# Performance work log

Hardware: AMD Instinct MI355X
Metric: run time of the kernel (lower is better)

The kernel has to match this reference:

```python
import jax
import jax.numpy as jnp
from jax import lax


D_MODEL = 2048
BATCH = 1
SEQ = 8192
DEPTH = 2

CTX_LEN = 256
GRID_W = 64
Q_BLOCK = 128
ROPE_BASE = 10000.0
EPS = 1e-6
N_BRANCH = 4
BRANCH_W = 1024
CONV_W = 1024
CONV_K = 3
GQA_HEADS = 8
GQA_KV_HEADS = 2
GQA_GROUP = GQA_HEADS // GQA_KV_HEADS
GQA_HEAD_DIM = 128
GQA_KV_W = GQA_KV_HEADS * GQA_HEAD_DIM
MLA_HEADS = 8
MLA_Q_RANK = 512
MLA_KV_RANK = 512
MLA_NOPE = 128
MLA_ROPE = 64
MLA_V = 128
SGU_W = 1024
SGU_GROUPS = 8
SGU_CHUNK = 128
D_FF = 4 * D_MODEL

KV_COLS = 2 * GQA_KV_W + MLA_KV_RANK + MLA_ROPE
Q_COLS = GQA_HEADS * GQA_HEAD_DIM + MLA_Q_RANK
A_COLS = 3 * CONV_W
D_COLS = 2 * SGU_W
G_COLS = N_BRANCH * D_MODEL
IN_COLS = KV_COLS + Q_COLS + A_COLS + D_COLS + G_COLS
IN_SPLITS = (KV_COLS, KV_COLS + Q_COLS, KV_COLS + Q_COLS + A_COLS, KV_COLS + Q_COLS + A_COLS + D_COLS)
KV_SPLITS = (GQA_KV_W, 2 * GQA_KV_W, 2 * GQA_KV_W + MLA_KV_RANK)
Q_SPLITS = (GQA_HEADS * GQA_HEAD_DIM,)


def rms_norm(x, g):
    xf = x.astype(jnp.float32)
    y = xf * lax.rsqrt(jnp.mean(xf * xf, axis=-1, keepdims=True) + EPS)
    return (y * g.astype(jnp.float32)).astype(x.dtype)


def layer_norm(x, g, b):
    xf = x.astype(jnp.float32)
    mu = jnp.mean(xf, axis=-1, keepdims=True)
    xc = xf - mu
    y = xc * lax.rsqrt(jnp.mean(xc * xc, axis=-1, keepdims=True) + EPS)
    return (y * g.astype(jnp.float32) + b.astype(jnp.float32)).astype(x.dtype)


def modulate(x, g, shift, scale):
    return rms_norm(x, g) * (1 + scale) + shift


def adaln(cond, w, b):
    m = jax.nn.silu(cond) @ w + b
    if m.ndim == 2:
        m = m[:, None, :]
    return jnp.split(m, 6, axis=-1)


def axial_angles(n_tok, rot_dim):
    n_rows = n_tok // GRID_W
    row = jnp.repeat(jnp.arange(n_rows), GRID_W).astype(jnp.float32)
    col = jnp.tile(jnp.arange(GRID_W), n_rows).astype(jnp.float32)
    axis_dim = rot_dim // 2
    inv = ROPE_BASE ** (-jnp.arange(0, axis_dim, 2, dtype=jnp.float32) / axis_dim)
    return row[:, None] * inv, col[:, None] * inv


def rope_axis(x, ang):
    cos = jnp.cos(ang)[None, :, None, :].astype(x.dtype)
    sin = jnp.sin(ang)[None, :, None, :].astype(x.dtype)
    x1, x2 = jnp.split(x, 2, axis=-1)
    return jnp.concatenate([x1 * cos - x2 * sin, x1 * sin + x2 * cos], axis=-1)


def axial_rope(x, ang_row, ang_col):
    x_row, x_col = jnp.split(x, 2, axis=-1)
    return jnp.concatenate([rope_axis(x_row, ang_row), rope_axis(x_col, ang_col)], axis=-1)


def block_attention(q, k, v):
    B, S = q.shape[0], q.shape[1]
    n_blk = S // Q_BLOCK
    scale = q.shape[-1] ** -0.5
    qb = q.reshape((B, n_blk, Q_BLOCK) + q.shape[2:]).swapaxes(0, 1)

    def one_block(q_blk):
        s = jnp.einsum('bqhgd,bthd->bhgqt', q_blk, k).astype(jnp.float32) * scale
        p = jax.nn.softmax(s, axis=-1).astype(v.dtype)
        return jnp.einsum('bhgqt,bthe->bqhge', p, v)

    out = lax.map(one_block, qb)
    return out.swapaxes(0, 1).reshape((B, S) + out.shape[3:])


def short_conv(x, w):
    S = x.shape[1]
    pad = CONV_K // 2
    xp = jnp.pad(x, ((0, 0), (pad, pad), (0, 0)))
    out = xp[:, 0:S] * w[0]
    for tap in range(1, CONV_K):
        out = out + xp[:, tap:tap + S] * w[tap]
    return out


def spatial_gating(u, v, ln_g, ln_b, w_s, b_s):
    B, S, _ = v.shape
    n_chunk = S // SGU_CHUNK
    v = layer_norm(v, ln_g, ln_b)
    vc = v.reshape(B, n_chunk, SGU_CHUNK, SGU_GROUPS, SGU_W // SGU_GROUPS)
    mixed = jnp.einsum('gpq,bnqgc->bnpgc', w_s, vc) + b_s.T[:, :, None]
    return u * mixed.reshape(B, S, SGU_W)


def attn_kv(p_kv, lp, rope_b, rope_c):
    B, S, _ = p_kv.shape
    k_b, v_b, c_kv, k_r = jnp.split(p_kv, KV_SPLITS, axis=-1)
    k_b = rms_norm(k_b.reshape(B, S, GQA_KV_HEADS, GQA_HEAD_DIM), lp['k_norm_g'])
    v_b = v_b.reshape(B, S, GQA_KV_HEADS, GQA_HEAD_DIM)
    c_kv = rms_norm(c_kv, lp['mla_kv_norm_g'])
    kv = (c_kv @ lp['w_ukv']).reshape(B, S, MLA_HEADS, MLA_NOPE + MLA_V)
    k_nope, v_c = jnp.split(kv, (MLA_NOPE,), axis=-1)
    k_r = k_r[:, :, None, :]
    if rope_b is not None:
        k_b = axial_rope(k_b, *rope_b)
        k_r = axial_rope(k_r, *rope_c)
    k_c = jnp.concatenate([k_nope, jnp.broadcast_to(k_r, (B, S, MLA_HEADS, MLA_ROPE))], axis=-1)
    return k_b, v_b, k_c, v_c


def attn_q(p_q, lp, rope_b, rope_c):
    B, S, _ = p_q.shape
    q_b, c_q = jnp.split(p_q, Q_SPLITS, axis=-1)
    q_b = rms_norm(q_b.reshape(B, S, GQA_HEADS, GQA_HEAD_DIM), lp['q_norm_g'])
    c_q = rms_norm(c_q, lp['mla_q_norm_g'])
    q_c = (c_q @ lp['w_uq']).reshape(B, S, MLA_HEADS, MLA_NOPE + MLA_ROPE)
    q_nope, q_rope = jnp.split(q_c, (MLA_NOPE,), axis=-1)
    if rope_b is not None:
        q_b = axial_rope(q_b, *rope_b)
        q_rope = axial_rope(q_rope, *rope_c)
    q_b = q_b.reshape(B, S, GQA_KV_HEADS, GQA_GROUP, GQA_HEAD_DIM)
    q_c = jnp.concatenate([q_nope, q_rope], axis=-1)[:, :, :, None, :]
    return q_b, q_c


def token_mixer(h, lp, rope_b, rope_c, ctx_kv):
    B, S, _ = h.shape
    p = h @ lp['w_in']
    p_kv, p_q, p_a, p_d, p_g = jnp.split(p, IN_SPLITS, axis=-1)
    kv_self = attn_kv(p_kv, lp, rope_b, rope_c)
    if ctx_kv is None:
        k_b, v_b, k_c, v_c = kv_self
    else:
        k_b, v_b, k_c, v_c = [jnp.concatenate([kc, ks], axis=1) for kc, ks in zip(ctx_kv, kv_self)]
    q_b, q_c = attn_q(p_q, lp, rope_b, rope_c)
    y_b = block_attention(q_b, k_b, v_b).reshape(B, S, BRANCH_W)
    y_c = block_attention(q_c, k_c, v_c).reshape(B, S, BRANCH_W)
    gate_b, gate_c, x_a = jnp.split(p_a, 3, axis=-1)
    y_a = gate_b * short_conv(gate_c * x_a, lp['conv_w'])
    u, v = jnp.split(jax.nn.gelu(p_d), 2, axis=-1)
    y_d = spatial_gating(u, v, lp['sgu_ln_g'], lp['sgu_ln_b'], lp['sgu_w_s'], lp['sgu_b_s'])
    gates = jax.nn.sigmoid(p_g + lp['b_gate']).reshape(B, S, N_BRANCH, D_MODEL)
    ys = jnp.stack([y_a, y_b, y_c, y_d], axis=2)
    branch = jnp.einsum('bsie,ied->bsid', ys, lp['w_branch'])
    merged = jnp.sum(gates * branch, axis=2)
    return merged @ lp['w_out'], kv_self


def ffn(h, w1, w2):
    return jnp.square(jax.nn.relu(h @ w1)) @ w2


def setup_inputs(seed: int = 0) -> dict:
    key = jax.random.key(seed)
    ks = jax.random.split(key, 26)

    def nrm(i, shape, scale):
        return jax.random.normal(ks[i], shape, jnp.float32) * scale

    def gain(i, shape):
        return 1.0 + 0.02 * jax.random.normal(ks[i], shape, jnp.float32)

    L = DEPTH
    return {
        'x': nrm(0, (BATCH, SEQ, D_MODEL), 1.0),
        'c': nrm(1, (BATCH, D_MODEL), 1.0),
        'ctx': nrm(2, (BATCH, CTX_LEN, D_MODEL), 1.0),
        'c_ctx': nrm(3, (D_MODEL,), 1.0),
        'w_ada': nrm(4, (L, D_MODEL, 6 * D_MODEL), D_MODEL ** -0.5),
        'b_ada': nrm(5, (L, 6 * D_MODEL), 0.02),
        'norm_mix_g': gain(6, (L, D_MODEL)),
        'w_in': nrm(7, (L, D_MODEL, IN_COLS), D_MODEL ** -0.5),
        'b_gate': nrm(8, (L, G_COLS), 0.02),
        'conv_w': nrm(9, (L, CONV_K, CONV_W), CONV_K ** -0.5),
        'q_norm_g': gain(10, (L, GQA_HEAD_DIM)),
        'k_norm_g': gain(11, (L, GQA_HEAD_DIM)),
        'mla_q_norm_g': gain(12, (L, MLA_Q_RANK)),
        'mla_kv_norm_g': gain(13, (L, MLA_KV_RANK)),
        'w_uq': nrm(14, (L, MLA_Q_RANK, MLA_HEADS * (MLA_NOPE + MLA_ROPE)), MLA_Q_RANK ** -0.5),
        'w_ukv': nrm(15, (L, MLA_KV_RANK, MLA_HEADS * (MLA_NOPE + MLA_V)), MLA_KV_RANK ** -0.5),
        'sgu_ln_g': gain(16, (L, SGU_W)),
        'sgu_ln_b': nrm(17, (L, SGU_W), 0.02),
        'sgu_w_s': nrm(18, (L, SGU_GROUPS, SGU_CHUNK, SGU_CHUNK), SGU_CHUNK ** -0.5),
        'sgu_b_s': nrm(19, (L, SGU_GROUPS, SGU_CHUNK), 0.02),
        'w_branch': nrm(20, (L, N_BRANCH, BRANCH_W, D_MODEL), BRANCH_W ** -0.5),
        'w_out': nrm(21, (L, D_MODEL, D_MODEL), D_MODEL ** -0.5),
        'norm_ffn_g': gain(22, (L, D_MODEL)),
        'w_ff1': nrm(23, (L, D_MODEL, D_FF), D_MODEL ** -0.5),
        'w_ff2': nrm(24, (L, D_FF, D_MODEL), D_FF ** -0.5),
        'final_norm_g': gain(25, (D_MODEL,)),
    }


def reference(x, c, ctx, c_ctx, w_ada, b_ada, norm_mix_g, w_in, b_gate, conv_w, q_norm_g, k_norm_g,
              mla_q_norm_g, mla_kv_norm_g, w_uq, w_ukv, sgu_ln_g, sgu_ln_b, sgu_w_s, sgu_b_s,
              w_branch, w_out, norm_ffn_g, w_ff1, w_ff2, final_norm_g):
    S = x.shape[1]
    rope_b = axial_angles(S, GQA_HEAD_DIM)
    rope_c = axial_angles(S, MLA_ROPE)
    z = ctx
    for l in range(DEPTH):
        lp = {
            'w_in': w_in[l], 'b_gate': b_gate[l], 'conv_w': conv_w[l],
            'q_norm_g': q_norm_g[l], 'k_norm_g': k_norm_g[l],
            'mla_q_norm_g': mla_q_norm_g[l], 'mla_kv_norm_g': mla_kv_norm_g[l],
            'w_uq': w_uq[l], 'w_ukv': w_ukv[l],
            'sgu_ln_g': sgu_ln_g[l], 'sgu_ln_b': sgu_ln_b[l], 'sgu_w_s': sgu_w_s[l], 'sgu_b_s': sgu_b_s[l],
            'w_branch': w_branch[l], 'w_out': w_out[l],
        }
        sh1, sc1, g1, sh2, sc2, g2 = adaln(c, w_ada[l], b_ada[l])
        csh1, csc1, cg1, csh2, csc2, cg2 = adaln(c_ctx, w_ada[l], b_ada[l])
        hz = modulate(z, norm_mix_g[l], csh1, csc1)
        last = l == DEPTH - 1
        if last:
            ctx_kv = attn_kv(hz @ w_in[l][:, :KV_COLS], lp, None, None)
        else:
            mz, ctx_kv = token_mixer(hz, lp, None, None, None)
        hx = modulate(x, norm_mix_g[l], sh1, sc1)
        mx, _ = token_mixer(hx, lp, rope_b, rope_c, ctx_kv)
        x = x + g1 * mx
        x = x + g2 * ffn(modulate(x, norm_ffn_g[l], sh2, sc2), w_ff1[l], w_ff2[l])
        if not last:
            z = z + cg1 * mz
            z = z + cg2 * ffn(modulate(z, norm_ffn_g[l], csh2, csc2), w_ff1[l], w_ff2[l])
    return rms_norm(x, final_norm_g)
```

## Files before the change

kernel.hip:

```cpp
#include <hip/hip_runtime.h>
#include <hip/hip_cooperative_groups.h>
#include <cstdio>
#include <cstdint>
namespace cg = cooperative_groups;
#ifndef PHM
#define PHM 0xFFFF
#endif
#ifndef EN192
#define EN192 1
#endif
#ifndef EN128
#define EN128 1
#endif

#define LAS __attribute__((address_space(3)))
typedef unsigned short bf16_t;
typedef short bf16x8 __attribute__((ext_vector_type(8)));
typedef short s16x4 __attribute__((ext_vector_type(4)));
typedef float f32x4 __attribute__((ext_vector_type(4)));
typedef float f32x16 __attribute__((ext_vector_type(16)));
typedef unsigned u32x4 __attribute__((ext_vector_type(4)));
typedef unsigned u32x2 __attribute__((ext_vector_type(2)));

constexpr int DM = 2048, SEQ = 8192, CTXL = 256, TALL = SEQ + CTXL;
constexpr int NIN = 15936, NINP = 16128;
constexpr int P_KB = 0, P_VB = 256, P_CKV = 512, P_KR = 1024, P_QB = 1280, P_CQ = 2304, P_GB = 2816, P_GC = 3840, P_XA = 4864,
              P_U = 5888, P_V = 6912, P_G = 7936;
constexpr int DFF = 8192;
constexpr float EPS = 1e-6f;
constexpr int NWAVES = 8, NTHR = 512;

constexpr size_t MiB = 1u << 20;
constexpr size_t WS_MOD = 0;
constexpr size_t WS_TABB = 256 * 1024;
constexpr size_t WS_TABC = 320 * 1024;
constexpr size_t WS_STATS = 512 * 1024;
constexpr size_t WS_W0 = 1 * MiB, W_LSTRIDE = 155 * MiB;
constexpr size_t WO_IN = 0, WO_UQ = 63 * MiB, WO_UKV = WO_UQ + 3 * MiB / 2, WO_BR = WO_UKV + 2 * MiB, WO_OUT = WO_BR + 16 * MiB,
                 WO_F1 = WO_OUT + 8 * MiB, WO_F2 = WO_F1 + 32 * MiB, WO_SG = WO_F2 + 32 * MiB;
constexpr size_t WS_H = 311 * MiB, WS_P = 344 * MiB, WS_KB = 604 * MiB, WS_KR = 609 * MiB, WS_QB = 611 * MiB, WS_CKVN = 628 * MiB,
                 WS_CQN = 637 * MiB, WS_QC = 646 * MiB, WS_KVU = 671 * MiB, WS_YS = 704 * MiB, WS_MRG = 770 * MiB, WS_MG = 836 * MiB,
                 WS_XS = 869 * MiB, WS_ZSLAB = 935 * MiB, WS_END = 967 * MiB;
constexpr size_t YS_STRIDE = (size_t)TALL * 1024;
static_assert(WO_SG + 2 * 8 * 128 * 128 <= W_LSTRIDE, "weights map");

constexpr int LDS_BYTES = 132 * 1024;

__device__ __forceinline__ float bf2f(bf16_t v) { return __uint_as_float(((unsigned)v) << 16); }
__device__ __forceinline__ float bf2f_s(short v) { return __uint_as_float(((unsigned)(unsigned short)v) << 16); }
__device__ __forceinline__ unsigned f2bf(float f) { unsigned u = __float_as_uint(f); return (u + 0x7fffu + ((u >> 16) & 1u)) >> 16; }
__device__ __forceinline__ unsigned pk2(float lo, float hi) { return f2bf(lo) | (f2bf(hi) << 16); }
__device__ __forceinline__ unsigned cvt_pk_bf16(float lo, float hi) { unsigned r; asm volatile("v_cvt_pk_bf16_f32 %0, %1, %2" : "=v"(r) : "v"(lo), "v"(hi)); return r; }
__device__ __forceinline__ float wave_sum(float v) {
#pragma unroll
    for (int o = 1; o < 64; o <<= 1) v += __shfl_xor(v, o);
    return v;
}
__device__ __forceinline__ float half_sum(float v) {
#pragma unroll
    for (int o = 1; o < 32; o <<= 1) v += __shfl_xor(v, o);
    return v;
}

namespace pg8 {
constexpr int BM = 256, BK = 64, HALF = 128, HTB = HALF * BK * 2, STAGE_BYTES = 8 * HTB, NXCD = 8, WGM = 8;
__host__ __device__ __forceinline__ int lds_byte(int r, int c) { const int st = (r >> 4) * 2 + (c >> 5), rr = r & 15, cc = c & 31, ob = rr * 64 + cc * 2; return st * 1024 + (ob ^ (((ob >> 9) & 1) << 5)); }
__host__ __device__ __forceinline__ void stage_rc(int b, int& R, int& C) { const int st = b / 1024, sb = b % 1024, swz = sb ^ (((sb >> 9) & 1) << 5); R = (st >> 1) * 16 + swz / 64; C = (st & 1) * 32 + (swz % 64) / 2; }
__host__ __device__ __forceinline__ int perm32(int rho) { const int n = rho >> 4, i = rho & 15; return 8 * (i >> 2) + 4 * n + (i & 3); }
struct Unit { int pm, pn, z; };

struct SchedWide {
    const bf16_t* A; const bf16_t* Bt; int K, nM, nN, nwg, xpm, xn, G, c;
    __device__ bool next(int i, Unit& u) const {
        long L = (long)i * G + c;
        if (L < nwg) {
            int wgid = (int)L; { const int q = nwg / NXCD, r = nwg % NXCD, xcd = wgid % NXCD, off = wgid / NXCD; wgid = (xcd < r ? xcd * (q + 1) : r * (q + 1) + (xcd - r) * q) + off; }
            const int nig = WGM * nN, gid = wgid / nig, fm = gid * WGM, gsz = (nM - fm) < WGM ? (nM - fm) : WGM;
            u.pm = fm + ((wgid % nig) % gsz); u.pn = (wgid % nig) / gsz; u.z = 0; return true;
        }
        L -= nwg; if (L < xn) { u.pm = xpm; u.pn = (int)L; u.z = 0; return true; }
        return false;
    }
    __device__ __forceinline__ int nt(const Unit&) const { return K / BK; }
    __device__ __forceinline__ const char* aptr(const Unit& u) const { return (const char*)A + (size_t)u.pm * BM * K * 2; }
    __device__ __forceinline__ const char* bptr(const Unit& u) const { return (const char*)Bt + (size_t)u.pn * BM * K * 2; }
};
struct SchedNarrow {
    const bf16_t* A; const bf16_t* Bt; int K, nM, ntiles, G, c;
    __device__ bool next(int i, Unit& u) const { const int t = i * G + c; if (t >= ntiles) return false; u.pm = t % nM; u.pn = t / nM; u.z = 0; return true; }
// ... 364 lines not shown
    sr_[i].ks0 = *(const bf16x8*)(&K0[(long)((k0) + sr) * ldk0 + sc]); sr_[i].ks1 = *(const bf16x8*)(&K0[(long)((k0) + 32 + sr) * ldk0 + sc]); \
    if constexpr (DQ == 192) sr_[i].ks2 = *(const bf16x8*)(&K1[(long)((k0) + sr2) * ldk1 + sc2]); } while (0)
#define SWRITE(b, i) do { *(bf16x8*)(V_lds + (b) * SHM_V + vst0) = sr_[i].vs0;          \
    *(bf16x8*)(V_lds + (b) * SHM_V + vst1) = sr_[i].vs1; int kc = sc * 2;               \
    *(bf16x8*)(K_lds + (b) * SHM_K + kswz<DQ>(sr, kc)) = sr_[i].ks0;                       \
    *(bf16x8*)(K_lds + (b) * SHM_K + kswz<DQ>(32 + sr, kc)) = sr_[i].ks1;                  \
    if constexpr (DQ == 192) *(bf16x8*)(K_lds + (b) * SHM_K + kswz<DQ>(sr2, 256 + sc2 * 2)) = sr_[i].ks2; } while (0)
#define SWAIT() asm volatile("s_waitcnt vmcnt(0)" ::: "memory")
#define RESC(a) do { if (__any((a) < 1.f)) { if (hi == 0) al_l[r32] = (a); asm volatile("s_waitcnt lgkmcnt(0)" ::: "memory"); \
    _Pragma("unroll") for (int d = 0; d < 4; ++d) _Pragma("unroll") for (int r = 0; r < 16; ++r) o[d][r] *= al_l[crow(r, hi)]; } } while (0)
  f32x16 pA0, pA1, pB0, pB1; float mnA, mnB, alA, alB; bf16x8 pa0, pa1, pa2, pa3; const int NT = seq / KVBLK;
  SLOAD(0, 0); SWAIT(); SWRITE(0, 0); __syncthreads();
  qkt<DQ>(pA0, pA1, K_lds, qr, qx, kb); partialSM<DQ>(pA0, pA1, m_reg, mnA, alA);
  SLOAD(0, KVBLK);
  SWAIT(); SWRITE(1, 0); __syncthreads();
  for (int j = 1; j + 1 < NT; j += 2) {
    SBAR(); qkt<DQ>(pB0, pB1, K_lds + SHM_K, qr, qx, kb);
    finishSM(pA0, pA1, alA, l_reg, pa0, pa1, pa2, pa3); SBAR();
    SLOAD(0, (j + 1) * KVBLK); SBAR();
    pv_d0(o, vb0, pa0, pa1, pa2, pa3); partialSM<DQ>(pB0, pB1, m_reg, mnB, alB);
    __syncthreads(); SWAIT(); SWRITE(0, 0);
    RESC(alB); __syncthreads();
    SBAR(); qkt<DQ>(pA0, pA1, K_lds, qr, qx, kb);
    finishSM(pB0, pB1, alB, l_reg, pa0, pa1, pa2, pa3); SBAR();
    SLOAD(0, (j + 2) * KVBLK); SBAR();
    pv_d0(o, vb0 + (int)SHM_V, pa0, pa1, pa2, pa3); partialSM<DQ>(pA0, pA1, m_reg, mnA, alA);
    __syncthreads(); SWAIT(); SWRITE(1, 0);
    RESC(alA); __syncthreads();
  }
  SBAR(); qkt<DQ>(pB0, pB1, K_lds + SHM_K, qr, qx, kb);
  finishSM(pA0, pA1, alA, l_reg, pa0, pa1, pa2, pa3); SBAR();
  pv_d0(o, vb0, pa0, pa1, pa2, pa3); partialSM<DQ>(pB0, pB1, m_reg, mnB, alB);
  __syncthreads(); RESC(alB);
  finishSM(pB0, pB1, alB, l_reg, pa0, pa1, pa2, pa3); SBAR();
  pv_d0(o, vb0 + (int)SHM_V, pa0, pa1, pa2, pa3);
  if (hi == 0) li_l[r32] = l_reg; asm volatile("s_waitcnt lgkmcnt(0)" ::: "memory");
  float rli[16];
#pragma unroll
  for (int r = 0; r < 16; ++r) rli[r] = __builtin_amdgcn_rcpf(li_l[crow(r, hi)]);
  bf16_t* Ow = Ob + (long)(wid * QBLK) * ldo;
#pragma unroll
  for (int r = 0; r < 16; ++r) { int orow = crow(r, hi);
#pragma unroll
    for (int d0 = 0; d0 < 4; ++d0) Ow[(long)orow * ldo + d0 * 32 + r32] = (bf16_t)f2bf(o[d0][r] * rli[r]); }
  __syncthreads();
#undef SLOAD
#undef SWRITE
#undef SWAIT
#undef RESC
}
#undef SBAR
}

struct Params { const float* in[26]; float* out; unsigned char* ws; };
enum { I_X = 0, I_C, I_CTX, I_CCTX, I_WADA, I_BADA, I_NMIXG, I_WIN, I_BGATE, I_CONVW, I_QNG, I_KNG, I_MQNG, I_MKVNG, I_WUQ, I_WUKV, I_SLNG, I_SLNB,
       I_SWS, I_SBS, I_WBR, I_WOUT, I_NFFNG, I_WFF1, I_WFF2, I_FNG };

__device__ __forceinline__ void transpose_item(const float* W, int K, int N, bf16_t* WT, bool padmode, LAS float* scr, int item, int lane) {
    const int nblk = N / 64, kb = item / nblk, nb = item % nblk, k0 = 64 * kb, n0 = 64 * nb;
    const int lr = lane >> 4, lc = (lane & 15) * 4;
    f32x4 v[16];
#pragma unroll
    for (int i = 0; i < 16; ++i) v[i] = *(const f32x4*)(W + (size_t)(k0 + 4 * i + lr) * N + n0 + lc);
#pragma unroll
    for (int i = 0; i < 16; ++i) { LAS float* d = scr + (4 * i + lr) * 65 + lc; d[0] = v[i][0]; d[1] = v[i][1]; d[2] = v[i][2]; d[3] = v[i][3]; }
    asm volatile("s_waitcnt lgkmcnt(0)" ::: "memory");
    const int c = lane & 7; const int roff = (padmode && n0 >= 1088) ? 192 : 0;
#pragma unroll
    for (int j = 0; j < 8; ++j) { const int n = (lane >> 3) + 8 * j; const LAS float* s = scr + (8 * c) * 65 + n;
        u32x4 o; o.x = pk2(s[0 * 65], s[1 * 65]); o.y = pk2(s[2 * 65], s[3 * 65]); o.z = pk2(s[4 * 65], s[5 * 65]); o.w = pk2(s[6 * 65], s[7 * 65]);
        *(u32x4*)(WT + (size_t)(roff + n0 + n) * K + k0 + 8 * c) = o; }
    asm volatile("s_waitcnt lgkmcnt(0)" ::: "memory");
}

typedef const Params __attribute__((address_space(4))) KParams;
__global__ void __launch_bounds__(NTHR, 2) mega_fwd(Params p_arg) {
    extern __shared__ __attribute__((aligned(16))) unsigned char lds_raw[];
    cg::grid_group grid = cg::this_grid();
    LAS unsigned char* lds = (LAS unsigned char*)lds_raw;
    const int tid0 = threadIdx.x, wave = __builtin_amdgcn_readfirstlane(tid0 >> 6);
    const int G = gridDim.x;
#define PHASE_IDS() int tid = tid0; asm volatile("" : "+v"(tid)); const int lane = tid & 63; (void)lane
    const int NGW = G * NWAVES;
#define WS_PTRS() KParams* pk_ = (KParams*)__builtin_amdgcn_kernarg_segment_ptr(); asm volatile("" : "+s"(pk_)); KParams& p = *pk_;   \
    unsigned char* ws = p.ws; asm volatile("" : "+s"(ws)); int bx_ = blockIdx.x; asm volatile("" : "+s"(bx_)); const int bx = bx_, gw = bx * NWAVES + wave; (void)gw; \
    float* MOD = (float*)(ws + WS_MOD); float2* tabB = (float2*)(ws + WS_TABB); float2* tabC = (float2*)(ws + WS_TABC); float2* stats = (float2*)(ws + WS_STATS); \
    bf16_t* H = (bf16_t*)(ws + WS_H); bf16_t* P = (bf16_t*)(ws + WS_P); bf16_t* U = (bf16_t*)(ws + WS_P); \
    bf16_t* KB = (bf16_t*)(ws + WS_KB); bf16_t* KR = (bf16_t*)(ws + WS_KR); bf16_t* QB = (bf16_t*)(ws + WS_QB); \
    bf16_t* CKVN = (bf16_t*)(ws + WS_CKVN); bf16_t* CQN = (bf16_t*)(ws + WS_CQN); bf16_t* QC = (bf16_t*)(ws + WS_QC); bf16_t* KVU = (bf16_t*)(ws + WS_KVU); \
    bf16_t* YS = (bf16_t*)(ws + WS_YS); float* MRG = (float*)(ws + WS_MRG); bf16_t* MG = (bf16_t*)(ws + WS_MG); float* XS = (float*)(ws + WS_XS); float* ZSLAB = (float*)(ws + WS_ZSLAB); \
    (void)MOD; (void)tabB; (void)tabC; (void)stats; (void)H; (void)P; (void)U; (void)KB; (void)KR; (void)QB; (void)CKVN; (void)CQN; (void)QC; (void)KVU; (void)YS; (void)MRG; (void)MG; (void)XS; (void)ZSLAB
#define LAYER_PTRS() unsigned char* wl = ws + WS_W0 + l * W_LSTRIDE; \
    const bf16_t* Win_t = (const bf16_t*)(wl + WO_IN); const bf16_t* Wuq_t = (const bf16_t*)(wl + WO_UQ); const bf16_t* Wukv_t = (const bf16_t*)(wl + WO_UKV); \
    const bf16_t* Wbr_t = (const bf16_t*)(wl + WO_BR); const bf16_t* Wout_t = (const bf16_t*)(wl + WO_OUT); const bf16_t* W1_t = (const bf16_t*)(wl + WO_F1); \
    const bf16_t* W2_t = (const bf16_t*)(wl + WO_F2); const bf16_t* Wsg = (const bf16_t*)(wl + WO_SG); \
    const float* modx = MOD + (size_t)(l * 2 + 0) * 12288; const float* modz = MOD + (size_t)(l * 2 + 1) * 12288; \
    const float* xsrc = l0 ? p.in[I_X] : XS; const float* zsrc = l0 ? p.in[I_CTX] : XS + (size_t)SEQ * DM; \
    (void)Win_t; (void)Wuq_t; (void)Wukv_t; (void)Wbr_t; (void)Wout_t; (void)W1_t; (void)W2_t; (void)Wsg; (void)modx; (void)modz; (void)xsrc; (void)zsrc

#if (PHM & 1)
    {
        PHASE_IDS(); WS_PTRS();
#if (PHM & 4096)
        LAS float* sl = (LAS float*)lds;
        LAS float* red = (LAS float*)(lds + 16384);
        if (bx < 192) {
            for (int i = tid; i < 4096; i += NTHR) { const int cond = i >> 11, k = i & 2047; const float v = (cond ? p.in[I_CCTX] : p.in[I_C])[k]; sl[i] = v / (1.f + __expf(-v)); }
            __syncthreads();
        }
        for (int item = bx; item < 192; item += G) {
            typedef float f32x2 __attribute__((ext_vector_type(2)));
            const int l = item / 96, n0 = (item % 96) * 128;
            const float* wp = p.in[I_WADA] + (size_t)l * DM * 12288 + n0 + lane * 2;
            f32x2 a0 = (f32x2){0.f, 0.f}, a1 = a0;
#pragma unroll 16
            for (int kk = 0; kk < 256; ++kk) { const int k = wave * 256 + kk; const f32x2 wv = *(const f32x2*)(wp + (size_t)k * 12288); a0 += wv * sl[k]; a1 += wv * sl[2048 + k]; }
            *(LAS f32x2*)(red + (wave * 2 + 0) * 128 + lane * 2) = a0; *(LAS f32x2*)(red + (wave * 2 + 1) * 128 + lane * 2) = a1;
            __syncthreads();
            if (tid < 256) { const int cond = tid >> 7, col = tid & 127; float s = p.in[I_BADA][(size_t)l * 12288 + n0 + col];
#pragma unroll
              for (int w = 0; w < 8; ++w) s += red[(w * 2 + cond) * 128 + col];
              MOD[(size_t)(l * 2 + cond) * 12288 + n0 + col] = s; }
            __syncthreads();
        }
#endif
#if (PHM & 8192)
        for (int idx = bx * NTHR + tid; idx < 128 * 48; idx += G * NTHR) {
            const int pos = idx / 48, j = idx % 48;
            if (j < 32) { const float inv = powf(10000.0f, -(float)(2 * j) / 64.0f); const float ang = (float)pos * inv; tabB[pos * 32 + j] = make_float2(cosf(ang), sinf(ang)); }
            else { const int i = j - 32; const float inv = powf(10000.0f, -(float)(2 * i) / 32.0f); const float ang = (float)pos * inv; tabC[pos * 16 + i] = make_float2(cosf(ang), sinf(ang)); }
        }
#endif
#if (PHM & 16384)
        for (int idx = bx * NTHR + tid; idx < 2 * 131072 / 4; idx += G * NTHR) {
            const int l = idx / 32768, r = idx % 32768; const f32x4 v = *(const f32x4*)(p.in[I_SWS] + (size_t)idx * 4);
            u32x2 o; o.x = pk2(v[0], v[1]); o.y = pk2(v[2], v[3]);
            *(u32x2*)((bf16_t*)(ws + WS_W0 + l * W_LSTRIDE + WO_SG) + (size_t)r * 4) = o;
        }
#endif
        __syncthreads();
#if (PHM & 32768)
        LAS float* scr = (LAS float*)(lds + wave * 16640);
        constexpr int PER_L = 7968 + 192 + 256 + 2048 + 1024 + 4096 + 4096;
        for (int it = gw; it < 2 * PER_L; it += NGW) {
            const int l = it / PER_L; int r = it % PER_L; unsigned char* wl = ws + WS_W0 + l * W_LSTRIDE;
            if (r < 7968) { transpose_item(p.in[I_WIN] + (size_t)l * DM * NIN, DM, NIN, (bf16_t*)(wl + WO_IN), true, scr, r, lane); continue; } r -= 7968;
            if (r < 192) { transpose_item(p.in[I_WUQ] + (size_t)l * 512 * 1536, 512, 1536, (bf16_t*)(wl + WO_UQ), false, scr, r, lane); continue; } r -= 192;
            if (r < 256) { transpose_item(p.in[I_WUKV] + (size_t)l * 512 * 2048, 512, 2048, (bf16_t*)(wl + WO_UKV), false, scr, r, lane); continue; } r -= 256;
            if (r < 2048) { const int br = r >> 9; transpose_item(p.in[I_WBR] + (size_t)(l * 4 + br) * 1024 * DM, 1024, DM, (bf16_t*)(wl + WO_BR) + (size_t)br * DM * 1024, false, scr, r & 511, lane); continue; } r -= 2048;
            if (r < 1024) { transpose_item(p.in[I_WOUT] + (size_t)l * DM * DM, DM, DM, (bf16_t*)(wl + WO_OUT), false, scr, r, lane); continue; } r -= 1024;
            if (r < 4096) { transpose_item(p.in[I_WFF1] + (size_t)l * DM * DFF, DM, DFF, (bf16_t*)(wl + WO_F1), false, scr, r, lane); continue; } r -= 4096;
            transpose_item(p.in[I_WFF2] + (size_t)l * DFF * DM, DFF, DM, (bf16_t*)(wl + WO_F2), false, scr, r, lane);
        }
#endif
    }
    #endif
        grid.sync();

    for (int l = 0; l < 2; ++l) {
        const bool l0 = (l == 0);
        const int TQ = l0 ? TALL : SEQ;
        const int nMq = TQ / 256;

#if (PHM & 2)
        {
        WS_PTRS(); LAYER_PTRS();
        PHASE_IDS();
            const float* gmix = p.in[I_NMIXG] + (size_t)l * DM;
            for (int row = gw; row < TALL; row += NGW) {
                const bool isz = row >= SEQ; const float* src = isz ? zsrc + (size_t)(row - SEQ) * DM : xsrc + (size_t)row * DM; const float* md = isz ? modz : modx;
                f32x4 v[8]; float ss = 0.f;
#pragma unroll
                for (int j = 0; j < 8; ++j) v[j] = *(const f32x4*)(src + (lane + 64 * j) * 4);
                if (isz && !l0) {
                    const float* g2z = MOD + (size_t)12288 + 5 * 2048;
#pragma unroll
                    for (int j = 0; j < 8; ++j) { const int c = (lane + 64 * j) * 4; f32x4 s = (f32x4){0.f, 0.f, 0.f, 0.f};
                        for (int ks = 0; ks < 16; ++ks) s += *(const f32x4*)(ZSLAB + ((size_t)ks * 256 + (row - SEQ)) * DM + c);
                        v[j] += *(const f32x4*)(g2z + c) * s; }
                }
#pragma unroll
                for (int j = 0; j < 8; ++j) ss += v[j][0] * v[j][0] + v[j][1] * v[j][1] + v[j][2] * v[j][2] + v[j][3] * v[j][3];
                const float r = rsqrtf(wave_sum(ss) * (1.f / DM) + EPS);
#pragma unroll
                for (int j = 0; j < 8; ++j) { const int c = (lane + 64 * j) * 4; const f32x4 g = *(const f32x4*)(gmix + c), sh = *(const f32x4*)(md + c), sc = *(const f32x4*)(md + 2048 + c);
                    f32x4 h = (v[j] * r * g) * (sc + 1.f) + sh; u32x2 o; o.x = pk2(h[0], h[1]); o.y = pk2(h[2], h[3]); *(u32x2*)(H + (size_t)row * DM + c) = o; }
            }
        }
        #endif
        grid.sync();

#if (PHM & 4)
        {
        WS_PTRS(); LAYER_PTRS();
            pg8::SchedWide S{H, Win_t, DM, nMq, NINP / 256, nMq * (NINP / 256), 32, l0 ? 0 : 5, G, bx};
            pg8::EpiAct E{P, NINP, P, NINP, p.in[I_BGATE] + (size_t)l * 8192, P_G, P_U / 256, P_G / 256, -1};
            pg8::gemm_phase<pg8::EpiAct, pg8::SchedWide, true, true>(lds, DM, S, E);
        }
        #endif
        grid.sync();

#if (PHM & 8)
        {
        WS_PTRS(); LAYER_PTRS();
        PHASE_IDS();
            const float* kng = p.in[I_KNG] + l * 128; const float* qng = p.in[I_QNG] + l * 128;
            const float* mqg = p.in[I_MQNG] + l * 512; const float* mkg = p.in[I_MKVNG] + l * 512; const float* cw = p.in[I_CONVW] + (size_t)l * 3 * 1024;
            for (int t = gw; t < TALL; t += NGW) {
                const bool isz = t >= SEQ, full = l0 || !isz; const bf16_t* pr = P + (size_t)t * NINP;
                const int li = lane & 31, hh = lane >> 5;
                const float2 csr = tabB[(t >> 6) * 32 + li], csc = tabB[(t & 63) * 32 + li];
                { const bf16_t* s = pr + P_KB + hh * 128 + li; float y0 = bf2f(s[0]), y1 = bf2f(s[32]), y2 = bf2f(s[64]), y3 = bf2f(s[96]);
                  const float r = rsqrtf(half_sum(y0 * y0 + y1 * y1 + y2 * y2 + y3 * y3) * (1.f / 128.f) + EPS);
                  y0 *= r * kng[li]; y1 *= r * kng[32 + li]; y2 *= r * kng[64 + li]; y3 *= r * kng[96 + li];
                  if (!isz) { const float a0 = y0 * csr.x - y1 * csr.y, a1 = y0 * csr.y + y1 * csr.x, a2 = y2 * csc.x - y3 * csc.y, a3 = y2 * csc.y + y3 * csc.x; y0 = a0; y1 = a1; y2 = a2; y3 = a3; }
                  bf16_t* d = KB + (size_t)t * 256 + hh * 128 + li; d[0] = (bf16_t)f2bf(y0); d[32] = (bf16_t)f2bf(y1); d[64] = (bf16_t)f2bf(y2); d[96] = (bf16_t)f2bf(y3); }
                { const bf16x8 v = *(const bf16x8*)(pr + P_CKV + lane * 8); float f[8], ss = 0.f;
#pragma unroll
                  for (int j = 0; j < 8; ++j) { f[j] = bf2f_s(v[j]); ss += f[j] * f[j]; }
                  const float r = rsqrtf(wave_sum(ss) * (1.f / 512.f) + EPS); u32x4 o;
                  o.x = pk2(f[0] * r * mkg[lane * 8 + 0], f[1] * r * mkg[lane * 8 + 1]); o.y = pk2(f[2] * r * mkg[lane * 8 + 2], f[3] * r * mkg[lane * 8 + 3]);
                  o.z = pk2(f[4] * r * mkg[lane * 8 + 4], f[5] * r * mkg[lane * 8 + 5]); o.w = pk2(f[6] * r * mkg[lane * 8 + 6], f[7] * r * mkg[lane * 8 + 7]);
                  *(u32x4*)(CKVN + (size_t)t * 512 + lane * 8) = o; }
                if (lane < 32) { const int ax = lane >> 4, i = lane & 15; const bf16_t* s = pr + P_KR + ax * 32 + i; float x1 = bf2f(s[0]), x2 = bf2f(s[16]);
                  if (!isz) { const float2 cs = tabC[(ax ? (t & 63) : (t >> 6)) * 16 + i]; const float a = x1 * cs.x - x2 * cs.y, b = x1 * cs.y + x2 * cs.x; x1 = a; x2 = b; }
                  bf16_t* d = KR + (size_t)t * 64 + ax * 32 + i; d[0] = (bf16_t)f2bf(x1); d[16] = (bf16_t)f2bf(x2); }
                if (full) {
#pragma unroll
                    for (int it = 0; it < 4; ++it) { const int hd = it * 2 + hh; const bf16_t* s = pr + P_QB + hd * 128 + li; float y0 = bf2f(s[0]), y1 = bf2f(s[32]), y2 = bf2f(s[64]), y3 = bf2f(s[96]);
                      const float r = rsqrtf(half_sum(y0 * y0 + y1 * y1 + y2 * y2 + y3 * y3) * (1.f / 128.f) + EPS);
                      y0 *= r * qng[li]; y1 *= r * qng[32 + li]; y2 *= r * qng[64 + li]; y3 *= r * qng[96 + li];
                      if (!isz) { const float a0 = y0 * csr.x - y1 * csr.y, a1 = y0 * csr.y + y1 * csr.x, a2 = y2 * csc.x - y3 * csc.y, a3 = y2 * csc.y + y3 * csc.x; y0 = a0; y1 = a1; y2 = a2; y3 = a3; }
                      bf16_t* d = QB + (size_t)t * 1024 + hd * 128 + li; d[0] = (bf16_t)f2bf(y0); d[32] = (bf16_t)f2bf(y1); d[64] = (bf16_t)f2bf(y2); d[96] = (bf16_t)f2bf(y3); }
                    { const bf16x8 v = *(const bf16x8*)(pr + P_CQ + lane * 8); float f[8], ss = 0.f;
#pragma unroll
                      for (int j = 0; j < 8; ++j) { f[j] = bf2f_s(v[j]); ss += f[j] * f[j]; }
                      const float r = rsqrtf(wave_sum(ss) * (1.f / 512.f) + EPS); u32x4 o;
                      o.x = pk2(f[0] * r * mqg[lane * 8 + 0], f[1] * r * mqg[lane * 8 + 1]); o.y = pk2(f[2] * r * mqg[lane * 8 + 2], f[3] * r * mqg[lane * 8 + 3]);
                      o.z = pk2(f[4] * r * mqg[lane * 8 + 4], f[5] * r * mqg[lane * 8 + 5]); o.w = pk2(f[6] * r * mqg[lane * 8 + 6], f[7] * r * mqg[lane * 8 + 7]);
                      *(u32x4*)(CQN + (size_t)t * 512 + lane * 8) = o; }
                    { const int tlo = isz ? SEQ : 0, thi = isz ? TALL : SEQ; const bool hp = t > tlo, hn = t + 1 < thi;
#pragma unroll
                      for (int q = 0; q < 2; ++q) { const int c = lane * 16 + q * 8;
                        const bf16x8 gb = *(const bf16x8*)(pr + P_GB + c), gc = *(const bf16x8*)(pr + P_GC + c), xa = *(const bf16x8*)(pr + P_XA + c);
                        bf16x8 gcp = gc, xap = xa, gcn = gc, xan = xa;
                        if (hp) { gcp = *(const bf16x8*)(pr - NINP + P_GC + c); xap = *(const bf16x8*)(pr - NINP + P_XA + c); }
                        if (hn) { gcn = *(const bf16x8*)(pr + NINP + P_GC + c); xan = *(const bf16x8*)(pr + NINP + P_XA + c); }
                        float y[8];
#pragma unroll
                        for (int j = 0; j < 8; ++j) { const float uc = bf2f_s(gc[j]) * bf2f_s(xa[j]); const float up = hp ? bf2f_s(gcp[j]) * bf2f_s(xap[j]) : 0.f; const float un = hn ? bf2f_s(gcn[j]) * bf2f_s(xan[j]) : 0.f;
                          y[j] = bf2f_s(gb[j]) * (cw[c + j] * up + cw[1024 + c + j] * uc + cw[2048 + c + j] * un); }
                        u32x4 o; o.x = pk2(y[0], y[1]); o.y = pk2(y[2], y[3]); o.z = pk2(y[4], y[5]); o.w = pk2(y[6], y[7]);
                        *(u32x4*)(YS + (size_t)t * 1024 + c) = o; } }
                    { const bf16x8 v0 = *(const bf16x8*)(pr + P_V + lane * 16), v1 = *(const bf16x8*)(pr + P_V + lane * 16 + 8); float f[16], s = 0.f;
#pragma unroll
                      for (int j = 0; j < 8; ++j) { f[j] = bf2f_s(v0[j]); f[8 + j] = bf2f_s(v1[j]); s += f[j] + f[8 + j]; }
                      const float mean = wave_sum(s) * (1.f / 1024.f); float q = 0.f;
#pragma unroll
                      for (int j = 0; j < 16; ++j) { const float d = f[j] - mean; q += d * d; }
                      const float rstd = rsqrtf(wave_sum(q) * (1.f / 1024.f) + EPS);
                      if (lane == 0) stats[t] = make_float2(mean, rstd); }
                }
            }
        }
        #endif
        grid.sync();

#if (PHM & 16)
        {
        WS_PTRS(); LAYER_PTRS();
            pg8::SchedDual S{CQN, Wuq_t, CKVN, Wukv_t, 512, nMq, nMq * 6, TALL / 256, (TALL / 256) * 8, G, bx};
            pg8::EpiAct E{QC, 1536, KVU, 2048, nullptr, 0, 1 << 30, 1 << 30, 0};
            pg8::gemm_phase<pg8::EpiAct, pg8::SchedDual, true, true>(lds, 512, S, E);
            __syncthreads();
        PHASE_IDS();
            const float* lng = p.in[I_SLNG] + l * 1024; const float* lnb = p.in[I_SLNB] + l * 1024; const float* bs = p.in[I_SBS] + l * 1024;
            LAS bf16_t* VnT = (LAS bf16_t*)lds;
            const int r32 = lane & 31, hi = lane >> 5;
            for (int item = bx; item < (TQ / 128) * 8; item += G) {
                const int ch = item >> 3, g = item & 7, t0 = ch * 128;
                { const int q = tid >> 2, cs = (tid & 3) * 32; const float2 st = stats[t0 + q]; const bf16_t* src = P + (size_t)(t0 + q) * NINP + P_V + g * 128 + cs;
#pragma unroll
                  for (int k4 = 0; k4 < 4; ++k4) { const bf16x8 v = *(const bf16x8*)(src + k4 * 8);
#pragma unroll
                    for (int j = 0; j < 8; ++j) { const int c = cs + k4 * 8 + j; const float f = (bf2f_s(v[j]) - st.x) * st.y * lng[g * 128 + c] + lnb[g * 128 + c]; VnT[c * 136 + q] = (bf16_t)f2bf(f); } } }
                __syncthreads();
                const int pb = wave >> 1, cb0 = (wave & 1) * 2;
                f32x16 acc0 = {}, acc1 = {};
                const bf16_t* Ap = Wsg + (size_t)g * 16384 + (pb * 32 + r32) * 128 + hi * 8;
#pragma unroll
                for (int ks = 0; ks < 8; ++ks) { const bf16x8 a = *(const bf16x8*)(Ap + ks * 16);
                    const bf16x8 b0 = *(const LAS bf16x8*)(VnT + ((cb0 * 32 + r32) * 136 + ks * 16 + hi * 8)), b1 = *(const LAS bf16x8*)(VnT + (((cb0 + 1) * 32 + r32) * 136 + ks * 16 + hi * 8));
                    acc0 = __builtin_amdgcn_mfma_f32_32x32x16_bf16(a, b0, acc0, 0, 0, 0); acc1 = __builtin_amdgcn_mfma_f32_32x32x16_bf16(a, b1, acc1, 0, 0, 0); }
#pragma unroll
                for (int r = 0; r < 16; ++r) { const int pp = pb * 32 + att::crow(r, hi); const int t = t0 + pp; const float bias = bs[g * 128 + pp];
                    const int c0 = g * 128 + cb0 * 32 + r32; const bf16_t* up = P + (size_t)t * NINP + P_U; bf16_t* yp = YS + 3 * YS_STRIDE + (size_t)t * 1024;
                    yp[c0] = (bf16_t)f2bf(bf2f(up[c0]) * (acc0[r] + bias)); yp[c0 + 32] = (bf16_t)f2bf(bf2f(up[c0 + 32]) * (acc1[r] + bias)); }
                __syncthreads();
            }
        }
        #endif
        grid.sync();

#if (PHM & 32)
        {
        WS_PTRS(); LAYER_PTRS();
            const int h = bx & 7, qb = bx >> 3;
            const int nun = (l0 && bx < 8) ? 2 : 1;
#if EN192
            for (int ui = 0; ui < nun; ++ui) {
                const bool zu = ui == 1; const size_t r0 = zu ? (size_t)SEQ : (size_t)qb * 256; const size_t k0 = zu ? (size_t)SEQ : 0; const int seq = zu ? CTXL : TALL;
                att::attn_body<192, 1536, 2048, 64, 2048, 1024>(QC + r0 * 1536 + h * 192, KVU + k0 * 2048 + h * 256, KR + k0 * 64, KVU + k0 * 2048 + h * 256 + 128,
                                    YS + 2 * YS_STRIDE + r0 * 1024 + h * 128, seq, (char*)lds_raw, !zu, (int)r0, tabC);
            }
#endif
#if EN128
            for (int ui = 0; ui < nun; ++ui) {
                const bool zu = ui == 1; const size_t r0 = zu ? (size_t)SEQ : (size_t)qb * 256; const size_t k0 = zu ? (size_t)SEQ : 0; const int seq = zu ? CTXL : TALL;
                att::attn_body<128, 1024, 256, 64, NINP, 1024>(QB + r0 * 1024 + h * 128, KB + k0 * 256 + (h >> 2) * 128, nullptr, P + k0 * NINP + P_VB + (h >> 2) * 128,
                                    YS + 1 * YS_STRIDE + r0 * 1024 + h * 128, seq, (char*)lds_raw, false, 0, tabC);
            }
#endif
        }
        #endif
        grid.sync();

#if (PHM & 64)
        {
        WS_PTRS(); LAYER_PTRS();
            pg8::SchedBranch S{YS, Wbr_t, 1024, nMq, nMq * 8, G, bx, YS_STRIDE, (size_t)DM * 1024};
            pg8::EpiGate E{P, MRG, MG};
            pg8::gemm_phase<pg8::EpiGate, pg8::SchedBranch, true, true>(lds, 1024, S, E);
        }
        #endif
        grid.sync();

#if (PHM & 128)
        {
        WS_PTRS(); LAYER_PTRS();
            pg8::SchedNarrowZ S{MG, Wout_t, DM, 32, 256, G, bx, l0 ? 8 * 8 : 0, 256};
            pg8::EpiRes E{xsrc, zsrc, XS, modx + 2 * 2048, modz + 2 * 2048, 32, ZSLAB};
            pg8::gemm_phase<pg8::EpiRes, pg8::SchedNarrowZ, true, true>(lds, DM, S, E);
        }
        #endif
        grid.sync();

#if (PHM & 256)
        {
        WS_PTRS(); LAYER_PTRS();
        PHASE_IDS();
            const float* gffn = p.in[I_NFFNG] + (size_t)l * DM;
            for (int row = gw; row < TQ; row += NGW) {
                const bool isz = row >= SEQ; const float* src = isz ? zsrc + (size_t)(row - SEQ) * DM : XS + (size_t)row * DM; const float* md = isz ? modz : modx;
                f32x4 v[8]; float ss = 0.f;
#pragma unroll
                for (int j = 0; j < 8; ++j) v[j] = *(const f32x4*)(src + (lane + 64 * j) * 4);
                if (isz) {
#pragma unroll
                    for (int j = 0; j < 8; ++j) { const int c = (lane + 64 * j) * 4; f32x4 s = (f32x4){0.f, 0.f, 0.f, 0.f};
                        for (int ks = 0; ks < 8; ++ks) s += *(const f32x4*)(ZSLAB + ((size_t)ks * 256 + (row - SEQ)) * DM + c);
                        v[j] += *(const f32x4*)(modz + 2 * 2048 + c) * s; *(f32x4*)(XS + (size_t)row * DM + c) = v[j]; }
                }
#pragma unroll
                for (int j = 0; j < 8; ++j) ss += v[j][0] * v[j][0] + v[j][1] * v[j][1] + v[j][2] * v[j][2] + v[j][3] * v[j][3];
                const float r = rsqrtf(wave_sum(ss) * (1.f / DM) + EPS);
#pragma unroll
                for (int j = 0; j < 8; ++j) { const int c = (lane + 64 * j) * 4; const f32x4 g = *(const f32x4*)(gffn + c), sh = *(const f32x4*)(md + 3 * 2048 + c), sc = *(const f32x4*)(md + 4 * 2048 + c);
                    f32x4 h = (v[j] * r * g) * (sc + 1.f) + sh; u32x2 o; o.x = pk2(h[0], h[1]); o.y = pk2(h[2], h[3]); *(u32x2*)(H + (size_t)row * DM + c) = o; }
            }
        }
        #endif
        grid.sync();

#if (PHM & 512)
        {
        WS_PTRS(); LAYER_PTRS();
            pg8::SchedWide S{H, W1_t, DM, nMq, DFF / 256, nMq * (DFF / 256), 0, 0, G, bx};
            pg8::EpiAct E{U, DFF, U, DFF, nullptr, 0, 1 << 30, 1 << 30, 3};
            pg8::gemm_phase<pg8::EpiAct, pg8::SchedWide, true, true>(lds, DM, S, E);
        }
        #endif
        grid.sync();

#if (PHM & 1024)
        {
        WS_PTRS(); LAYER_PTRS();
            pg8::SchedNarrowZ S{U, W2_t, DFF, 32, 256, G, bx, l0 ? 8 * 16 : 0, 512};
            pg8::EpiRes E{XS, XS + (size_t)SEQ * DM, XS, modx + 5 * 2048, modz + 5 * 2048, 32, ZSLAB};
            pg8::gemm_phase<pg8::EpiRes, pg8::SchedNarrowZ, true, true>(lds, DFF, S, E);
        }
        #endif
        grid.sync();
    }

    {
        WS_PTRS();
        PHASE_IDS();
        const float* gf = p.in[I_FNG];
        for (int row = gw; row < SEQ; row += NGW) {
            const float* src = XS + (size_t)row * DM; f32x4 v[8]; float ss = 0.f;
#pragma unroll
            for (int j = 0; j < 8; ++j) { v[j] = *(const f32x4*)(src + (lane + 64 * j) * 4); ss += v[j][0] * v[j][0] + v[j][1] * v[j][1] + v[j][2] * v[j][2] + v[j][3] * v[j][3]; }
            const float r = rsqrtf(wave_sum(ss) * (1.f / DM) + EPS);
#pragma unroll
            for (int j = 0; j < 8; ++j) { const int c = (lane + 64 * j) * 4; const f32x4 g = *(const f32x4*)(gf + c); *(f32x4*)(p.out + (size_t)row * DM + c) = v[j] * r * g; }
        }
    }
}

extern "C" void kernel_launch(void* const* d_in, const int* in_sizes, int n_in, void* d_out, int out_size, void* d_ws, size_t ws_size, hipStream_t stream) {
    static int grid = 0;
    if (grid == 0) {
        if (n_in != 26 || out_size != SEQ * DM || ws_size < WS_END) { fprintf(stderr, "kernel_launch: unexpected shapes (n_in %d out %d ws %zu, need ws >= %zu)\n", n_in, out_size, ws_size, (size_t)WS_END); grid = -1; return; }
        int dev = 0, cus = 0, per_cu = 0;
        hipGetDevice(&dev); hipDeviceGetAttribute(&cus, hipDeviceAttributeMultiprocessorCount, dev);
        if (hipFuncSetAttribute((const void*)mega_fwd, hipFuncAttributeMaxDynamicSharedMemorySize, LDS_BYTES) != hipSuccess) { fprintf(stderr, "kernel_launch: hipFuncSetAttribute failed\n"); grid = -1; return; }
        hipOccupancyMaxActiveBlocksPerMultiprocessor(&per_cu, (const void*)mega_fwd, NTHR, LDS_BYTES);
        (void)hipGetLastError();
        if (per_cu < 1) fprintf(stderr, "kernel_launch: occupancy query says %d blocks per CU\n", per_cu);
        grid = 256;
        if (cus != 256) fprintf(stderr, "kernel_launch: device has %d CUs; this kernel is built for a 256-workgroup grid\n", cus);
    }
    if (grid < 0) return;
    Params p{};
    for (int i = 0; i < 26; ++i) p.in[i] = (const float*)d_in[i];
    p.out = (float*)d_out; p.ws = (unsigned char*)d_ws;
    void* args[] = {&p};
    hipError_t e = hipLaunchCooperativeKernel((const void*)mega_fwd, dim3(grid), dim3(NTHR), args, LDS_BYTES, stream);
    if (e != hipSuccess) fprintf(stderr, "kernel_launch: cooperative launch failed: %s\n", hipGetErrorString(e));
}
```

Measured before the change: 5.346 ms.

## Replace cooperative grid.sync with hierarchical per-XCD atomic barrier

Swaps each inter-phase grid.sync for a custom two-level barrier. Blocks first count arrivals per XCD, then one leader per XCD arrives at a global counter, with generation counters and acquire/release fences. The aim is to cut the cost and cross-die contention of the cooperative-groups grid barrier across the many phases. It also adds repetition macros for profiling (defaulting to 1), plus a spin timeout that could silently break synchronisation if it fires.

```diff
diff --git a/kernel.hip b/kernel.hip
--- a/kernel.hip
+++ b/kernel.hip
@@ -5,6 +5,24 @@
 namespace cg = cooperative_groups;
 #ifndef PHM
 #define PHM 0xFFFF
+#endif
+#ifndef REP_F
+#define REP_F 1
+#endif
+#ifndef REP_B
+#define REP_B 1
+#endif
+#ifndef REP_J
+#define REP_J 1
+#endif
+#ifndef REP_P0
+#define REP_P0 1
+#endif
+#ifndef REP_SYNC
+#define REP_SYNC 1
+#endif
+#ifndef REP_EW
+#define REP_EW 1
 #endif
 #ifndef EN192
 #define EN192 1
@@ -35,6 +53,8 @@
 constexpr size_t WS_TABB = 256 * 1024;
 constexpr size_t WS_TABC = 320 * 1024;
 constexpr size_t WS_STATS = 512 * 1024;
+constexpr size_t WS_BAR = 768 * 1024;
+constexpr int LDS_BARST = 134144;
 constexpr size_t WS_W0 = 1 * MiB, W_LSTRIDE = 155 * MiB;
 constexpr size_t WO_IN = 0, WO_UQ = 63 * MiB, WO_UKV = WO_UQ + 3 * MiB / 2, WO_BR = WO_UKV + 2 * MiB, WO_OUT = WO_BR + 16 * MiB,
                  WO_F1 = WO_OUT + 8 * MiB, WO_F2 = WO_F1 + 32 * MiB, WO_SG = WO_F2 + 32 * MiB;
@@ -505,6 +525,68 @@
 #undef SBAR
 }
 
+
+#define XB_TMO      128
+#define XB_XCNT(j)  (256  + 64 * (j))
+#define XB_XSUB(j)  (1280 + 64 * (j))
+#define XB_XGEN(j)  (2304 + 64 * (j))
+#define XB_TOP      3328
+#define XB_TOPGEN   3392
+#define XCD_BAR_WORDS 3456
+#define XB_SPIN_CAP (1u << 20)
+__device__ __forceinline__ unsigned xb_ld(unsigned* p)              { return __hip_atomic_load(p, __ATOMIC_RELAXED, __HIP_MEMORY_SCOPE_AGENT); }
+__device__ __forceinline__ unsigned xb_add(unsigned* p, unsigned v) { return __hip_atomic_fetch_add(p, v, __ATOMIC_RELAXED, __HIP_MEMORY_SCOPE_AGENT); }
+__device__ __forceinline__ unsigned xb_xcc_id() { return (unsigned)__builtin_amdgcn_s_getreg((3 << 11) | 20) & 0xFu; }
+#define XB_SPIN(cond, bar) do { unsigned _sp = 0; while (cond) { __builtin_amdgcn_s_sleep(1); \
+    if ((++_sp & 255u) == 0u) { if (xb_ld(&(bar)[XB_TMO])) break; if (_sp > XB_SPIN_CAP) { atomicAdd(&(bar)[XB_TMO], 1u); break; } } } } while (0)
+struct XcdBarrier { unsigned* bar; unsigned x; volatile LAS unsigned* st; };
+__device__ __forceinline__ XcdBarrier xcd_barrier_post(unsigned* bar, volatile LAS unsigned* st) {
+    XcdBarrier b; b.bar = bar; b.x = xb_xcc_id(); b.st = st;
+    if (threadIdx.x == 0) (void)xb_add(&bar[XB_XCNT(b.x)], 1u);
+    return b;
+}
+__device__ __forceinline__ void xcd_barrier_complete(unsigned* bar, unsigned x, unsigned& nloc, unsigned& nx) {
+    const unsigned G = gridDim.x * gridDim.y * gridDim.z;
+    unsigned sum, cnt, mine, sp = 0u;
+    for (;;) {
+        sum = 0u; cnt = 0u; mine = 0u;
+#pragma unroll
+        for (unsigned j = 0; j < 16; ++j) { const unsigned c = xb_ld(&bar[XB_XCNT(j)]); sum += c; cnt += (c > 0u) ? 1u : 0u; mine = (j == x) ? c : mine; }
+        if (sum == G) break;
+        __builtin_amdgcn_s_sleep(1);
+        if ((++sp & 255u) == 0u) { if (xb_ld(&bar[XB_TMO])) break; if (sp > XB_SPIN_CAP) { atomicAdd(&bar[XB_TMO], 1u); break; } }
+    }
+    nloc = mine > 0u ? mine : 1u; nx = cnt > 0u ? cnt : 1u;
+}
+__device__ __forceinline__ void xcd_barrier(const XcdBarrier& b) {
+    asm volatile("s_waitcnt vmcnt(0)" ::: "memory");
+    __syncthreads();
+    if (threadIdx.x == 0) {
+        unsigned* bar = b.bar;
+        __builtin_amdgcn_s_waitcnt(0);
+        unsigned nloc = b.st[0], nx = b.st[1];
+        if (nloc == 0u) { xcd_barrier_complete(bar, b.x, nloc, nx); b.st[0] = nloc; b.st[1] = nx; }
+        const unsigned old = xb_add(&bar[XB_XSUB(b.x)], 1u);
+        const unsigned gen = old / nloc;
+        if (old + 1u == (gen + 1u) * nloc) {
+            __builtin_amdgcn_fence(__ATOMIC_RELEASE, "agent");
+            asm volatile("s_waitcnt vmcnt(0)" ::: "memory");
+            const unsigned og = xb_add(&bar[XB_TOP], 1u);
+            const unsigned tg = og / nx;
+            if (og + 1u == (tg + 1u) * nx) xb_add(&bar[XB_TOPGEN], 1u);
+            else XB_SPIN(xb_ld(&bar[XB_TOPGEN]) == tg, bar);
+            __builtin_amdgcn_fence(__ATOMIC_ACQUIRE, "agent");
+            xb_add(&bar[XB_XGEN(b.x)], 1u);
+            asm volatile("s_waitcnt vmcnt(0)" ::: "memory");
+        } else {
+            XB_SPIN(xb_ld(&bar[XB_XGEN(b.x)]) == gen, bar);
+            __builtin_amdgcn_fence(__ATOMIC_ACQUIRE, "agent");
+            asm volatile("s_waitcnt vmcnt(0)" ::: "memory");
+        }
+    }
+    __syncthreads();
+}
+
 struct Params { const float* in[26]; float* out; unsigned char* ws; };
 enum { I_X = 0, I_C, I_CTX, I_CCTX, I_WADA, I_BADA, I_NMIXG, I_WIN, I_BGATE, I_CONVW, I_QNG, I_KNG, I_MQNG, I_MKVNG, I_WUQ, I_WUKV, I_SLNG, I_SLNB,
        I_SWS, I_SBS, I_WBR, I_WOUT, I_NFFNG, I_WFF1, I_WFF2, I_FNG };
@@ -551,7 +633,12 @@
     const float* xsrc = l0 ? p.in[I_X] : XS; const float* zsrc = l0 ? p.in[I_CTX] : XS + (size_t)SEQ * DM; \
     (void)Win_t; (void)Wuq_t; (void)Wukv_t; (void)Wbr_t; (void)Wout_t; (void)W1_t; (void)W2_t; (void)Wsg; (void)modx; (void)modz; (void)xsrc; (void)zsrc
 
+    {
+        if (blockIdx.x == 0) for (int i = tid0; i < XCD_BAR_WORDS; i += NTHR) ((unsigned*)(p_arg.ws + WS_BAR))[i] = 0u;
+        if (tid0 < 2) ((volatile LAS unsigned*)(lds + LDS_BARST))[tid0] = 0u;
+    }
 #if (PHM & 1)
+    for (int rp0_ = 0; rp0_ < REP_P0; ++rp0_)
     {
         PHASE_IDS(); WS_PTRS();
 #if (PHM & 4096)
@@ -609,6 +696,7 @@
     }
     #endif
         grid.sync();
+        const XcdBarrier xb = xcd_barrier_post((unsigned*)(p_arg.ws + WS_BAR), (volatile LAS unsigned*)(lds + LDS_BARST));
 
     for (int l = 0; l < 2; ++l) {
         const bool l0 = (l == 0);
@@ -620,6 +708,7 @@
         WS_PTRS(); LAYER_PTRS();
         PHASE_IDS();
             const float* gmix = p.in[I_NMIXG] + (size_t)l * DM;
+            for (int rew_ = 0; rew_ < REP_EW; ++rew_)
             for (int row = gw; row < TALL; row += NGW) {
                 const bool isz = row >= SEQ; const float* src = isz ? zsrc + (size_t)(row - SEQ) * DM : xsrc + (size_t)row * DM; const float* md = isz ? modz : modx;
                 f32x4 v[8]; float ss = 0.f;
@@ -641,17 +730,18 @@
             }
         }
         #endif
-        grid.sync();
+        for (int rs_ = 0; rs_ < REP_SYNC; ++rs_) xcd_barrier(xb);
 
 #if (PHM & 4)
         {
         WS_PTRS(); LAYER_PTRS();
             pg8::SchedWide S{H, Win_t, DM, nMq, NINP / 256, nMq * (NINP / 256), 32, l0 ? 0 : 5, G, bx};
             pg8::EpiAct E{P, NINP, P, NINP, p.in[I_BGATE] + (size_t)l * 8192, P_G, P_U / 256, P_G / 256, -1};
-            pg8::gemm_phase<pg8::EpiAct, pg8::SchedWide, true, true>(lds, DM, S, E);
+            int nrep = REP_B; asm volatile("" : "+s"(nrep));
+            for (int rep = 0; rep < nrep; ++rep) pg8::gemm_phase<pg8::EpiAct, pg8::SchedWide, true, true>(lds, DM, S, E);
         }
         #endif
-        grid.sync();
+        for (int rs_ = 0; rs_ < REP_SYNC; ++rs_) xcd_barrier(xb);
 
 #if (PHM & 8)
         {
@@ -659,6 +749,7 @@
         PHASE_IDS();
             const float* kng = p.in[I_KNG] + l * 128; const float* qng = p.in[I_QNG] + l * 128;
             const float* mqg = p.in[I_MQNG] + l * 512; const float* mkg = p.in[I_MKVNG] + l * 512; const float* cw = p.in[I_CONVW] + (size_t)l * 3 * 1024;
+            for (int rew_ = 0; rew_ < REP_EW; ++rew_)
             for (int t = gw; t < TALL; t += NGW) {
                 const bool isz = t >= SEQ, full = l0 || !isz; const bf16_t* pr = P + (size_t)t * NINP;
                 const int li = lane & 31, hh = lane >> 5;
@@ -717,7 +808,7 @@
             }
         }
         #endif
-        grid.sync();
+        for (int rs_ = 0; rs_ < REP_SYNC; ++rs_) xcd_barrier(xb);
 
 #if (PHM & 16)
         {
@@ -730,6 +821,7 @@
             const float* lng = p.in[I_SLNG] + l * 1024; const float* lnb = p.in[I_SLNB] + l * 1024; const float* bs = p.in[I_SBS] + l * 1024;
             LAS bf16_t* VnT = (LAS bf16_t*)lds;
             const int r32 = lane & 31, hi = lane >> 5;
+            for (int rew_ = 0; rew_ < REP_EW; ++rew_)
             for (int item = bx; item < (TQ / 128) * 8; item += G) {
                 const int ch = item >> 3, g = item & 7, t0 = ch * 128;
                 { const int q = tid >> 2, cs = (tid & 3) * 32; const float2 st = stats[t0 + q]; const bf16_t* src = P + (size_t)(t0 + q) * NINP + P_V + g * 128 + cs;
@@ -753,30 +845,31 @@
             }
         }
         #endif
-        grid.sync();
+        for (int rs_ = 0; rs_ < REP_SYNC; ++rs_) xcd_barrier(xb);
 
 #if (PHM & 32)
         {
         WS_PTRS(); LAYER_PTRS();
             const int h = bx & 7, qb = bx >> 3;
             const int nun = (l0 && bx < 8) ? 2 : 1;
+            int nrepF = REP_F; asm volatile("" : "+s"(nrepF));
 #if EN192
-            for (int ui = 0; ui < nun; ++ui) {
-                const bool zu = ui == 1; const size_t r0 = zu ? (size_t)SEQ : (size_t)qb * 256; const size_t k0 = zu ? (size_t)SEQ : 0; const int seq = zu ? CTXL : TALL;
+            for (int ui = 0; ui < nun * nrepF; ++ui) {
+                const bool zu = (ui % nun) == 1; const size_t r0 = zu ? (size_t)SEQ : (size_t)qb * 256; const size_t k0 = zu ? (size_t)SEQ : 0; const int seq = zu ? CTXL : TALL;
                 att::attn_body<192, 1536, 2048, 64, 2048, 1024>(QC + r0 * 1536 + h * 192, KVU + k0 * 2048 + h * 256, KR + k0 * 64, KVU + k0 * 2048 + h * 256 + 128,
                                     YS + 2 * YS_STRIDE + r0 * 1024 + h * 128, seq, (char*)lds_raw, !zu, (int)r0, tabC);
             }
 #endif
 #if EN128
-            for (int ui = 0; ui < nun; ++ui) {
-                const bool zu = ui == 1; const size_t r0 = zu ? (size_t)SEQ : (size_t)qb * 256; const size_t k0 = zu ? (size_t)SEQ : 0; const int seq = zu ? CTXL : TALL;
+            for (int ui = 0; ui < nun * nrepF; ++ui) {
+                const bool zu = (ui % nun) == 1; const size_t r0 = zu ? (size_t)SEQ : (size_t)qb * 256; const size_t k0 = zu ? (size_t)SEQ : 0; const int seq = zu ? CTXL : TALL;
                 att::attn_body<128, 1024, 256, 64, NINP, 1024>(QB + r0 * 1024 + h * 128, KB + k0 * 256 + (h >> 2) * 128, nullptr, P + k0 * NINP + P_VB + (h >> 2) * 128,
                                     YS + 1 * YS_STRIDE + r0 * 1024 + h * 128, seq, (char*)lds_raw, false, 0, tabC);
             }
 #endif
         }
         #endif
-        grid.sync();
+        for (int rs_ = 0; rs_ < REP_SYNC; ++rs_) xcd_barrier(xb);
 
 #if (PHM & 64)
         {
@@ -786,7 +879,7 @@
             pg8::gemm_phase<pg8::EpiGate, pg8::SchedBranch, true, true>(lds, 1024, S, E);
         }
         #endif
-        grid.sync();
+        for (int rs_ = 0; rs_ < REP_SYNC; ++rs_) xcd_barrier(xb);
 
 #if (PHM & 128)
         {
@@ -796,13 +889,14 @@
             pg8::gemm_phase<pg8::EpiRes, pg8::SchedNarrowZ, true, true>(lds, DM, S, E);
         }
         #endif
-        grid.sync();
+        for (int rs_ = 0; rs_ < REP_SYNC; ++rs_) xcd_barrier(xb);
 
 #if (PHM & 256)
         {
         WS_PTRS(); LAYER_PTRS();
         PHASE_IDS();
             const float* gffn = p.in[I_NFFNG] + (size_t)l * DM;
+            for (int rew_ = 0; rew_ < REP_EW; ++rew_)
             for (int row = gw; row < TQ; row += NGW) {
                 const bool isz = row >= SEQ; const float* src = isz ? zsrc + (size_t)(row - SEQ) * DM : XS + (size_t)row * DM; const float* md = isz ? modz : modx;
                 f32x4 v[8]; float ss = 0.f;
@@ -823,17 +917,18 @@
             }
         }
         #endif
-        grid.sync();
+        for (int rs_ = 0; rs_ < REP_SYNC; ++rs_) xcd_barrier(xb);
 
 #if (PHM & 512)
         {
         WS_PTRS(); LAYER_PTRS();
             pg8::SchedWide S{H, W1_t, DM, nMq, DFF / 256, nMq * (DFF / 256), 0, 0, G, bx};
             pg8::EpiAct E{U, DFF, U, DFF, nullptr, 0, 1 << 30, 1 << 30, 3};
-            pg8::gemm_phase<pg8::EpiAct, pg8::SchedWide, true, true>(lds, DM, S, E);
+            int nrep = REP_J; asm volatile("" : "+s"(nrep));
+            for (int rep = 0; rep < nrep; ++rep) pg8::gemm_phase<pg8::EpiAct, pg8::SchedWide, true, true>(lds, DM, S, E);
         }
         #endif
-        grid.sync();
+        for (int rs_ = 0; rs_ < REP_SYNC; ++rs_) xcd_barrier(xb);
 
 #if (PHM & 1024)
         {
@@ -843,7 +938,7 @@
             pg8::gemm_phase<pg8::EpiRes, pg8::SchedNarrowZ, true, true>(lds, DFF, S, E);
         }
         #endif
-        grid.sync();
+        for (int rs_ = 0; rs_ < REP_SYNC; ++rs_) xcd_barrier(xb);
     }
 
     {
```

Measured after the change: 4.938 ms. 1.08x faster.
